# Optimization experiments

Measured on AMD Instinct MI355X. Metric: run time of the kernel, lower is better.

Reference implementation:

```python
"""Hybrid streaming-encoder trunk: DEPTH Hymba-style parallel-head-group layers.

Each layer (pre-RMSNorm before every sub-layer, plain residual adds):
  h += 0.5 * SwiGLU_1(rmsnorm(h))                      # macaron half-step FFN
  u  = rmsnorm(h); p = u @ w_in                         # ONE combined input projection
  y  = concat[ RWKV7_group(p[:, :, :RWKV_COLS]),        # RWKV-7 time mixing, 16 heads x 64
               FoX_group(p[:, :, RWKV_COLS:]) ]         # forgetting attention, 8 heads x 128
  h += y @ w_out                                        # ONE output projection
  h += 0.5 * SwiGLU_2(rmsnorm(h))                      # macaron half-step FFN
16 learned meta tokens are prepended before layer 0 and dropped after the final RMSNorm.
Both mixers are frame-causal (a frame reads only itself and earlier frames).

Inputs: x (BATCH, SEQ, D_MODEL) float32; per-layer parameters stacked on a leading
DEPTH axis; meta_tokens (N_META, D_MODEL); final_norm (D_MODEL,).
Output: (BATCH, SEQ, D_MODEL).
"""
import jax, jax.numpy as jnp
from jax import lax

D_MODEL = 2048
BATCH = 8
SEQ = 4096
DEPTH = 4

N_META = 16
D_MIX = D_MODEL
RWKV_WIDTH = D_MIX // 2
RWKV_HEAD = 64
RWKV_HEADS = RWKV_WIDTH // RWKV_HEAD
FOX_WIDTH = D_MIX - RWKV_WIDTH
FOX_HEAD = 128
FOX_HEADS = FOX_WIDTH // FOX_HEAD
W_LORA = 64
A_LORA = 64
G_LORA = 160
RWKV_COLS = 3 * RWKV_WIDTH + W_LORA + A_LORA + G_LORA
FOX_COLS = 3 * FOX_WIDTH + FOX_HEADS
D_IN = RWKV_COLS + FOX_COLS
D_FF = ((8 * D_MODEL // 3 + 255) // 256) * 256
Q_BLOCK = 128
NORM_EPS = 1e-6
LNX_EPS = 64e-5
L2_EPS = 1e-12
NEG_INF = -1e30


def rmsnorm(x, g):
    xf = x.astype(jnp.float32)
    y = xf * lax.rsqrt(jnp.mean(xf * xf, axis=-1, keepdims=True) + NORM_EPS)
    return (y * g.astype(jnp.float32)).astype(x.dtype)


def swiglu_ffn(x, w_gu, w_down):
    gate, up = jnp.split(x @ w_gu, 2, axis=-1)
    return (jax.nn.silu(gate) * up) @ w_down


def token_shift(p, mu):
    prev = jnp.pad(p, ((0, 0), (1, 0), (0, 0)))[:, :-1]
    return p + (prev - p) * mu


def rwkv7_scan(r, w, k, v, a, b):
    """All (B, L, H, N) float32. State S (B, H, N_value, N_key):
    S_t = S_{t-1} (diag(w_t) + a_t b_t^T) + v_t k_t^T ;  y_t = S_t r_t."""
    B, L, H, N = r.shape

    def step(S, inp):
        r_t, w_t, k_t, v_t, a_t, b_t = inp
        sa = jnp.einsum('bhvk,bhk->bhv', S, a_t)
        S = (S * w_t[:, :, None, :] + sa[..., None] * b_t[:, :, None, :]
             + v_t[..., None] * k_t[:, :, None, :])
        return S, jnp.einsum('bhvk,bhk->bhv', S, r_t)

    xs = tuple(jnp.swapaxes(t, 0, 1) for t in (r, w, k, v, a, b))
    S0 = jnp.zeros((B, H, N, N), jnp.float32)
    _, ys = lax.scan(step, S0, xs)
    return jnp.swapaxes(ys, 0, 1)


def rwkv7_group(p, mu, w0, w_up, a0, a_up, g_up, k_k, k_a, r_k, lnx_w, lnx_b):
    """RWKV-7 time mixing. p: (B, L, RWKV_COLS) -> (B, L, RWKV_WIDTH)."""
    B, L, _ = p.shape
    pf = token_shift(p.astype(jnp.float32), mu)
    c1 = RWKV_WIDTH
    c2, c3 = 2 * c1, 3 * c1
    c4 = c3 + W_LORA
    c5 = c4 + A_LORA
    r, k, v = pf[..., :c1], pf[..., c1:c2], pf[..., c2:c3]
    wd, ad, gd = pf[..., c3:c4], pf[..., c4:c5], pf[..., c5:]
    w_log = -jax.nn.softplus(-(w0 + jnp.tanh(wd) @ w_up)) - 0.5
    decay = jnp.exp(-jnp.exp(w_log))
    a = jax.nn.sigmoid(a0 + ad @ a_up)
    g = jax.nn.sigmoid(gd) @ g_up

    def heads(t):
        return t.reshape(B, L, RWKV_HEADS, RWKV_HEAD)

    kk = heads(k * k_k)
    kk = kk / jnp.maximum(jnp.sqrt(jnp.sum(kk * kk, axis=-1, keepdims=True)), L2_EPS)
    k = k * (1.0 + (a - 1.0) * k_a)
    rh, kh, vh, ah = heads(r), heads(k), heads(v), heads(a)
    y = rwkv7_scan(rh, heads(decay), kh, vh, -kk, kk * ah)
    mean = jnp.mean(y, axis=-1, keepdims=True)
    var = jnp.mean(jnp.square(y - mean), axis=-1, keepdims=True)
    y = ((y - mean) * lax.rsqrt(var + LNX_EPS)).reshape(B, L, RWKV_WIDTH) * lnx_w + lnx_b
    bonus = jnp.sum(rh * kh * r_k, axis=-1, keepdims=True) * vh
    out = (y + bonus.reshape(B, L, RWKV_WIDTH)) * g
    return out.astype(p.dtype)


def fox_group(p, b_f, out_gain):
    """Forgetting attention. p: (B, L, FOX_COLS) -> (B, L, FOX_WIDTH).
    logit[t, s] = q_t.k_s / sqrt(d) + sum_{s<j<=t} log f_j,  s <= t."""
    B, L, _ = p.shape
    W = FOX_WIDTH

    def heads(t):
        return jnp.transpose(t.reshape(B, L, FOX_HEADS, FOX_HEAD), (0, 2, 1, 3))

    q, k, v = heads(p[..., :W]), heads(p[..., W:2 * W]), heads(p[..., 2 * W:3 * W])
    log_f = jax.nn.log_sigmoid((p[..., 3 * W:] + b_f).astype(jnp.float32))
    c = jnp.transpose(jnp.cumsum(log_f, axis=1), (0, 2, 1))
    n_blocks = -(-L // Q_BLOCK)
    Lp = n_blocks * Q_BLOCK
    pad4 = ((0, 0), (0, 0), (0, Lp - L), (0, 0))
    q, k, v = [jnp.pad(t, pad4) for t in (q, k, v)]
    c = jnp.pad(c, ((0, 0), (0, 0), (0, Lp - L)))
    pos = jnp.arange(Lp)
    scale = FOX_HEAD ** -0.5
    outs = []
    for i in range(n_blocks):
        q0, q1 = i * Q_BLOCK, (i + 1) * Q_BLOCK
        s = jnp.einsum('bhqd,bhkd->bhqk', q[:, :, q0:q1], k[:, :, :q1]).astype(jnp.float32) * scale
        s = s + c[:, :, q0:q1, None] - c[:, :, None, :q1]
        mask = pos[None, :q1] <= pos[q0:q1, None]
        pr = jax.nn.softmax(jnp.where(mask, s, NEG_INF), axis=-1)
        outs.append(jnp.einsum('bhqk,bhkd->bhqd', pr.astype(v.dtype), v[:, :, :q1]))
    o = jnp.concatenate(outs, axis=2)[:, :, :L]
    o = jnp.transpose(o, (0, 2, 1, 3)).reshape(B, L, W)
    return rmsnorm(o, out_gain)


def setup_inputs(seed: int = 0) -> dict:
    key = jax.random.key(seed)
    ks = jax.random.split(key, 26)
    f32 = jnp.float32

    def nrm(k, shape, s):
        return jax.random.normal(k, shape, f32) * s

    def gain(k, shape):
        return 1.0 + 0.02 * jax.random.normal(k, shape, f32)

    return {
        "x": nrm(ks[0], (BATCH, SEQ, D_MODEL), 1.0),
        "meta_tokens": nrm(ks[1], (N_META, D_MODEL), 1.0),
        "ffn1_norm": gain(ks[2], (DEPTH, D_MODEL)),
        "ffn1_w_gu": nrm(ks[3], (DEPTH, D_MODEL, 2 * D_FF), D_MODEL ** -0.5),
        "ffn1_w_down": nrm(ks[4], (DEPTH, D_FF, D_MODEL), D_FF ** -0.5),
        "mix_norm": gain(ks[5], (DEPTH, D_MODEL)),
        "w_in": nrm(ks[6], (DEPTH, D_MODEL, D_IN), D_MODEL ** -0.5),
        "rwkv_mu": jax.random.uniform(ks[7], (DEPTH, RWKV_COLS), f32),
        "rwkv_w0": jax.random.uniform(ks[8], (DEPTH, RWKV_WIDTH), f32, -2.5, 0.5),
        "rwkv_w_up": nrm(ks[9], (DEPTH, W_LORA, RWKV_WIDTH), 0.5 * W_LORA ** -0.5),
        "rwkv_a0": nrm(ks[10], (DEPTH, RWKV_WIDTH), 0.1),
        "rwkv_a_up": nrm(ks[11], (DEPTH, A_LORA, RWKV_WIDTH), 0.5 * A_LORA ** -0.5),
        "rwkv_g_up": nrm(ks[12], (DEPTH, G_LORA, RWKV_WIDTH), G_LORA ** -0.5),
        "rwkv_k_k": 0.85 + nrm(ks[13], (DEPTH, RWKV_WIDTH), 0.05),
        "rwkv_k_a": 1.0 + nrm(ks[14], (DEPTH, RWKV_WIDTH), 0.05),
        "rwkv_r_k": nrm(ks[15], (DEPTH, RWKV_HEADS, RWKV_HEAD), 0.1),
        "rwkv_lnx_w": gain(ks[16], (DEPTH, RWKV_WIDTH)),
        "rwkv_lnx_b": nrm(ks[17], (DEPTH, RWKV_WIDTH), 0.02),
        "fox_b_f": jax.random.uniform(ks[18], (DEPTH, FOX_HEADS), f32, 1.0, 5.0),
        "fox_out_norm": gain(ks[19], (DEPTH, FOX_WIDTH)),
        "w_out": nrm(ks[20], (DEPTH, D_MIX, D_MODEL), D_MIX ** -0.5),
        "ffn2_norm": gain(ks[21], (DEPTH, D_MODEL)),
        "ffn2_w_gu": nrm(ks[22], (DEPTH, D_MODEL, 2 * D_FF), D_MODEL ** -0.5),
        "ffn2_w_down": nrm(ks[23], (DEPTH, D_FF, D_MODEL), D_FF ** -0.5),
        "final_norm": gain(ks[24], (D_MODEL,)),
    }


def reference(x, meta_tokens, ffn1_norm, ffn1_w_gu, ffn1_w_down, mix_norm, w_in,
              rwkv_mu, rwkv_w0, rwkv_w_up, rwkv_a0, rwkv_a_up, rwkv_g_up, rwkv_k_k,
              rwkv_k_a, rwkv_r_k, rwkv_lnx_w, rwkv_lnx_b, fox_b_f, fox_out_norm, w_out,
              ffn2_norm, ffn2_w_gu, ffn2_w_down, final_norm):
    B = x.shape[0]
    meta = jnp.broadcast_to(meta_tokens.astype(x.dtype)[None], (B, N_META, D_MODEL))
    h = jnp.concatenate([meta, x], axis=1)
    for l in range(DEPTH):
        h = h + 0.5 * swiglu_ffn(rmsnorm(h, ffn1_norm[l]), ffn1_w_gu[l], ffn1_w_down[l])
        p = rmsnorm(h, mix_norm[l]) @ w_in[l]
        y_rwkv = rwkv7_group(p[..., :RWKV_COLS], rwkv_mu[l], rwkv_w0[l], rwkv_w_up[l],
                             rwkv_a0[l], rwkv_a_up[l], rwkv_g_up[l], rwkv_k_k[l],
                             rwkv_k_a[l], rwkv_r_k[l], rwkv_lnx_w[l], rwkv_lnx_b[l])
        y_fox = fox_group(p[..., RWKV_COLS:], fox_b_f[l], fox_out_norm[l])
        h = h + jnp.concatenate([y_rwkv, y_fox], axis=-1) @ w_out[l]
        h = h + 0.5 * swiglu_ffn(rmsnorm(h, ffn2_norm[l]), ffn2_w_gu[l], ffn2_w_down[l])
    return rmsnorm(h, final_norm)[:, N_META:]
```

## Files before the change

kernel.hip:

```cpp
#include <hip/hip_runtime.h>
#include <hip/hip_bf16.h>
#include <cstdio>
#include <cstdint>

#define LAS __attribute__((address_space(3)))
namespace cfg {
constexpr int DM = 2048, NBATCH = 8, SEQ = 4096, NMETA = 16, DEPTH = 4;
constexpr int MMAIN = NBATCH * SEQ;
constexpr int MROWS = MMAIN + 256;
constexpr int DFF = 5632, NGU = 2 * DFF;
constexpr int RW = 1024, RH = 64, RNH = 16;
constexpr int FW = 1024, FH = 128, FNH = 8;
constexpr int RWKV_COLS = 3360, DIN = 6440;
constexpr int NIN = 6656;
constexpr int PRW = 3072, PSW = 512, QKVW = 3072;
constexpr int SEQP = 4160;
constexpr float NORM_EPS = 1e-6f, LNX_EPS = 64e-5f;
constexpr int NSS = 13;
constexpr size_t al256(size_t x) { return (x + 255) & ~(size_t)255; }
constexpr size_t WS_CTL = 0;
constexpr size_t CTL_BYTES = 65536;
constexpr size_t WS_SS = WS_CTL + CTL_BYTES;
constexpr size_t SS_BYTES = al256((size_t)NSS * 8 * MROWS * 4);
constexpr size_t ZERO_BYTES = CTL_BYTES + SS_BYTES;
constexpr size_t WS_SSM = WS_SS + SS_BYTES;
constexpr size_t SSM_BYTES = (size_t)NSS * 2048 * 4;
constexpr size_t WS_HMETA = WS_SSM + SSM_BYTES;
constexpr size_t WS_HB = WS_HMETA + (size_t)256 * DM * 4;
constexpr size_t WS_Y = WS_HB + (size_t)MROWS * DM * 2;
constexpr size_t WS_OVL = WS_Y + (size_t)MROWS * DM * 2;
constexpr size_t WS_ACT = WS_OVL;
constexpr size_t WS_PR = WS_OVL;
constexpr size_t WS_PS = WS_PR + (size_t)MROWS * PRW * 2;
constexpr size_t WS_QKV = WS_PS + (size_t)MROWS * PSW * 4;
constexpr size_t OVL_A = (size_t)MROWS * DFF * 2, OVL_B = (size_t)MROWS * PRW * 2 + (size_t)MROWS * PSW * 4 + (size_t)NBATCH * SEQP * QKVW * 2;
constexpr size_t WS_W = WS_OVL + al256(OVL_A > OVL_B ? OVL_A : OVL_B);
constexpr size_t W_GU = (size_t)NGU * DM * 2, W_D = (size_t)DM * DFF * 2, W_IN = (size_t)NIN * DM * 2, W_OUT = (size_t)DM * DM * 2;
constexpr size_t WO_GU1 = 0, WO_D1 = WO_GU1 + W_GU, WO_IN = WO_D1 + W_D, WO_OUT = WO_IN + W_IN, WO_GU2 = WO_OUT + W_OUT, WO_D2 = WO_GU2 + W_GU, W_LAYER = WO_D2 + W_D;
constexpr size_t WS_END = WS_W + (size_t)DEPTH * W_LAYER;
constexpr int LDS_BYTES = 147456;
constexpr int LDS_BARW = LDS_BYTES - 16;
}
__device__ __forceinline__ int ltid() { int t = (int)threadIdx.x; asm volatile("" : "+v"(t)); return t; }
__device__ __forceinline__ int lbid() { int t = (int)blockIdx.x; asm volatile("" : "+s"(t)); return t; }
__device__ __forceinline__ int lzero() { int t = 0; asm volatile("" : "+v"(t)); return t; }
namespace pg8 {
#define PG8_LAS __attribute__((address_space(3)))
typedef unsigned short bf16_t;
typedef short bf16x8 __attribute__((ext_vector_type(8)));
typedef float f32x4 __attribute__((ext_vector_type(4)));
typedef unsigned u32x4 __attribute__((ext_vector_type(4)));
constexpr int BM = 256, BK = 64, HALF = 128, HTB = HALF * BK * 2  , STAGE_BYTES = 8 * HTB, NXCD = 8, WGM = 8;

__host__ __device__ __forceinline__ int lds_byte(int r, int c) { const int st = (r >> 4) * 2 + (c >> 5), rr = r & 15, cc = c & 31, ob = rr * 64 + cc * 2; return st * 1024 + (ob ^ (((ob >> 9) & 1) << 5)); }
// ... 398 lines not shown
        float* d = P->out + (size_t)row * DM; f32x4 v[8]; float sq = 0.f;
#pragma unroll
        for (int i = 0; i < 4; ++i) { const u32x4 x = *(const u32x4*)(hb + (size_t)row * DM + i * 512 + lane * 8);
            v[2 * i] = (f32x4){__uint_as_float(x.x << 16), __uint_as_float(x.x & 0xffff0000u), __uint_as_float(x.y << 16), __uint_as_float(x.y & 0xffff0000u)};
            v[2 * i + 1] = (f32x4){__uint_as_float(x.z << 16), __uint_as_float(x.z & 0xffff0000u), __uint_as_float(x.w << 16), __uint_as_float(x.w & 0xffff0000u)}; }
#pragma unroll
        for (int i = 0; i < 8; ++i) sq += (v[i][0] * v[i][0] + v[i][1] * v[i][1]) + (v[i][2] * v[i][2] + v[i][3] * v[i][3]);
        sq = wave_sum(sq); const float rs = __builtin_amdgcn_rsqf(sq * (1.0f / 2048.0f) + NORM_EPS);
#pragma unroll
        for (int i = 0; i < 4; ++i) { const f32x4 g0 = *(const f32x4*)(g + i * 512 + lane * 8), g1 = *(const f32x4*)(g + i * 512 + lane * 8 + 4);
            *(f32x4*)(d + i * 512 + lane * 8) = v[2 * i] * rs * g0; *(f32x4*)(d + i * 512 + lane * 8 + 4) = v[2 * i + 1] * rs * g1; }
    }
}


typedef short bf16x8_t __attribute__((ext_vector_type(8)));
typedef short bf16x4_t __attribute__((ext_vector_type(4)));
namespace rk {
constexpr int RAWF = 0, RAWF_SZ = 18432, RAWH = 55296, RAWH_SZ = 6144, LXB = 73728, RS = 82944, KS = 87040, VS = 91136, KKN = 95232, ATP = 99328, RTP = 101376, BTP = 103424, KTP = 105472,
              BHT = 107520, KHT = 109568, VT = 111616, GT = 113664, AAK = 113920, RB = 114432, RKM = 114944, TINV = 115456, GG = 115968  , VF = 124160  , YR = 132352, BONP = 136448  , LDS_END = 136960;
}
template <int CTRL> __device__ __forceinline__ float dpp_f(float v) { return __builtin_bit_cast(float, __builtin_amdgcn_update_dpp(0, __builtin_bit_cast(int, v), CTRL, 0xf, 0xf, true)); }
__device__ __forceinline__ float row_sum16(float v) { v += dpp_f<0xB1>(v); v += dpp_f<0x4E>(v); v += dpp_f<0x141>(v); v += dpp_f<0x140>(v); return v; }
__device__ __forceinline__ float rdlane(float v, int l) { return __builtin_bit_cast(float, __builtin_amdgcn_readlane(__builtin_bit_cast(int, v), l)); }
__device__ __forceinline__ float wave_sum_dpp(float v) { v = row_sum16(v); return (rdlane(v, 0) + rdlane(v, 16)) + (rdlane(v, 32) + rdlane(v, 48)); }
#define RK_BAR() do { asm volatile("s_waitcnt lgkmcnt(0)" ::: "memory"); __builtin_amdgcn_s_barrier(); asm volatile("" ::: "memory"); } while (0)
__device__ __forceinline__ bf16_t bf1(float x) { return (bf16_t)(pk_bf16(x, 0.f) & 0xffffu); }
__device__ __forceinline__ bf16x4_t pack4(float a, float b, float c, float d) { u32x2 w; w.x = pk_bf16(a, b); w.y = pk_bf16(c, d); return __builtin_bit_cast(bf16x4_t, w); }
__device__ __forceinline__ float fast_sigmoid(float x) { return __builtin_amdgcn_rcpf(1.0f + __expf(-x)); }
__device__ __forceinline__ float fast_tanh(float x) { return 1.0f - 2.0f * __builtin_amdgcn_rcpf(__expf(2.0f * x) + 1.0f); }

__device__ __forceinline__ void rwkv_chunked(PP P, int l, int b, int h, LAS unsigned char* lds) {
    using namespace cfg;
    const int tid = ltid(), lane = tid & 63, wave = __builtin_amdgcn_readfirstlane(tid >> 6), n = lane & 15, g = lane >> 4;
    const bf16_t* PR = (const bf16_t*)(P->ws + WS_PR); const float* PS = (const float*)(P->ws + WS_PS); bf16_t* Y = (bf16_t*)(P->ws + WS_Y);
    const float* mu = P->in[I_MU] + l * RWKV_COLS;
    LAS float* RSm = (LAS float*)(lds + rk::RS); LAS float* KSm = (LAS float*)(lds + rk::KS); LAS float* VSm = (LAS float*)(lds + rk::VS); LAS float* KKNm = (LAS float*)(lds + rk::KKN);
    LAS bf16_t* LXB = (LAS bf16_t*)(lds + rk::LXB);
    LAS bf16_t* ATp = (LAS bf16_t*)(lds + rk::ATP); LAS bf16_t* RTp = (LAS bf16_t*)(lds + rk::RTP); LAS bf16_t* BTp = (LAS bf16_t*)(lds + rk::BTP); LAS bf16_t* KTp = (LAS bf16_t*)(lds + rk::KTP);
    LAS bf16_t* BHt = (LAS bf16_t*)(lds + rk::BHT); LAS bf16_t* KHt = (LAS bf16_t*)(lds + rk::KHT); LAS bf16_t* Vt = (LAS bf16_t*)(lds + rk::VT);
    LAS float* GTm = (LAS float*)(lds + rk::GT);
    LAS bf16_t* AAKm = (LAS bf16_t*)(lds + rk::AAK); LAS bf16_t* RBm = (LAS bf16_t*)(lds + rk::RB); LAS bf16_t* RKm = (LAS bf16_t*)(lds + rk::RKM); LAS bf16_t* TINVm = (LAS bf16_t*)(lds + rk::TINV);
    LAS float* YRm = (LAS float*)(lds + rk::YR);
    const int hj = h * 64 + lane;
    const float mur = mu[hj], muk = mu[1024 + hj], muv = mu[2048 + hj], kkw = P->in[I_KK][l * RW + hj], lnw = P->in[I_LNW][l * RW + hj], lnb = P->in[I_LNB][l * RW + hj];
    float mul[5];
#pragma unroll
    for (int q = 0; q < 5; ++q) mul[q] = (lane + 64 * q < 288) ? mu[3072 + lane + 64 * q] : 0.f;
    const int kw = wave & 3, key = 16 * kw + n, hk = h * 64 + key;
    const float w0k = P->in[I_W0][l * RW + hk], a0k = P->in[I_A0][l * RW + hk], kak = P->in[I_KA][l * RW + hk], rkk = P->in[I_RK][l * RW + hk];
    const int pp = 32 * (key >> 5) + 8 * ((key >> 2) & 3) + 4 * ((key >> 4) & 1) + (key & 3);
    bf16x8_t fA[2], fB[5];
    {
        const float* wu = P->in[I_WUP] + (size_t)l * 64 * RW + hk; const float* au = P->in[I_AUP] + (size_t)l * 64 * RW + hk; const float* gu = P->in[I_GUP] + (size_t)l * 160 * RW + hk;
#pragma unroll
        for (int s = 0; s < 5; ++s) { float v[8], u[8];
#pragma unroll
            for (int j = 0; j < 8; ++j) { const int k = 32 * s + 8 * g + j; v[j] = (wave < 4) ? (s < 2 ? au[(size_t)k * RW] : 0.f) : gu[(size_t)k * RW]; u[j] = (wave < 4 && s < 2) ? wu[(size_t)k * RW] : 0.f; }
            u32x4 w; w.x = pk_bf16(v[0], v[1]); w.y = pk_bf16(v[2], v[3]); w.z = pk_bf16(v[4], v[5]); w.w = pk_bf16(v[6], v[7]); fB[s] = __builtin_bit_cast(bf16x8_t, w);
            if (s < 2) { u32x4 x; x.x = pk_bf16(u[0], u[1]); x.y = pk_bf16(u[2], u[3]); x.z = pk_bf16(u[4], u[5]); x.w = pk_bf16(u[6], u[7]); fA[s] = __builtin_bit_cast(bf16x8_t, x); } }
    }
    f32x4 ST[4];
#pragma unroll
    for (int kb = 0; kb < 4; ++kb) ST[kb] = (f32x4){0.f, 0.f, 0.f, 0.f};
#define RK_DMA(c_) do { const int cc_ = (c_); const int row0_ = (cc_ == 0) ? MMAIN : b * SEQ + (cc_ - 1) * 16; const int bi_ = cc_ % 3; \
        _Pragma("unroll") for (int i_ = 0; i_ < 3; ++i_) { const int wp_ = wave + 8 * i_; if (wp_ < 18) { const int x_ = wp_ * 64 + lane; \
            __builtin_amdgcn_global_load_lds((const unsigned*)(PS + (size_t)(row0_ + x_ / 72) * PSW + (x_ % 72) * 4), (LAS unsigned*)(lds + rk::RAWF + bi_ * rk::RAWF_SZ + wp_ * 1024), 16, 0, 0); } } \
        if (wave < 6) { const int y_ = wave * 64 + lane; \
            __builtin_amdgcn_global_load_lds((const unsigned*)(PR + (size_t)(row0_ + y_ / 24) * PRW + ((y_ % 24) >> 3) * 1024 + h * 64 + (y_ & 7) * 8), (LAS unsigned*)(lds + rk::RAWH + bi_ * rk::RAWH_SZ + wave * 1024), 16, 0, 0); } } while (0)
#define RK_STAGE_A(ca_, t_) do { const int t = (t_); const int bc_ = (ca_) % 3, bp_ = ((ca_) + 2) % 3; \
        LAS const float* cF_ = (LAS const float*)(lds + rk::RAWF + bc_ * rk::RAWF_SZ); LAS const float* pF_ = (LAS const float*)(lds + rk::RAWF + bp_ * rk::RAWF_SZ); \
        LAS const bf16_t* cH_ = (LAS const bf16_t*)(lds + rk::RAWH + bc_ * rk::RAWH_SZ); LAS const bf16_t* pH_ = (LAS const bf16_t*)(lds + rk::RAWH + bp_ * rk::RAWH_SZ); \
        LAS const float* ctF = cF_ + t * 288; LAS const float* ptF = (t == 0) ? pF_ + 15 * 288 : cF_ + (t - 1) * 288; \
        LAS const bf16_t* ctH = cH_ + t * 192; LAS const bf16_t* ptH = (t == 0) ? pH_ + 15 * 192 : cH_ + (t - 1) * 192; \
        const float rc = bf2f(ctH[lane]), kc = bf2f(ctH[64 + lane]), vc = bf2f(ctH[128 + lane]); \
        const float rs = rc + (bf2f(ptH[lane]) - rc) * mur, ks = kc + (bf2f(ptH[64 + lane]) - kc) * muk, vs = vc + (bf2f(ptH[128 + lane]) - vc) * muv; \
        RSm[t * 64 + lane] = rs; KSm[t * 64 + lane] = ks; VSm[t * 64 + lane] = vs; \
        const float kkr = ks * kkw; const float n2 = wave_sum_dpp(kkr * kkr); KKNm[t * 64 + lane] = kkr * __builtin_amdgcn_rsqf(fmaxf(n2, 1e-24f)); \
        _Pragma("unroll") for (int q = 0; q < 5; ++q) { const int i = lane + 64 * q; if (i < 288) { const float xc = ctF[i]; const float x = xc + (ptF[i] - xc) * mul[q]; \
                LXB[t * 288 + i] = bf1(q == 0 ? fast_tanh(x) : (q == 1 ? x : fast_sigmoid(x))); } } } while (0)
#define RK_STAGE_F(cf_, t_) do { const int t = (t_); const int par_ = (cf_) & 1; const int rowF_ = ((cf_) == 0) ? MMAIN : b * SEQ + ((cf_) - 1) * 16; \
        LAS const float* Gp_ = (LAS const float*)(lds + rk::GG + par_ * 4096); LAS const float* Vp_ = (LAS const float*)(lds + rk::VF + par_ * 4096); LAS const float* Bp_ = (LAS const float*)(lds + rk::BONP + par_ * 256); \
        const float yv = YRm[t * 64 + lane]; \
        const float mean = wave_sum_dpp(yv) * (1.0f / 64.0f); const float d = yv - mean; const float var = wave_sum_dpp(d * d) * (1.0f / 64.0f); \
        const float yn = d * __builtin_amdgcn_rsqf(var + LNX_EPS) * lnw + lnb; \
        const float bonus = (Bp_[t] + Bp_[16 + t]) + (Bp_[32 + t] + Bp_[48 + t]); \
        const float o = (yn + bonus * Vp_[t * 64 + lane]) * Gp_[t * 64 + lane]; \
        if ((cf_) > 0 || b == 0) Y[(size_t)(rowF_ + t) * DM + hj] = bf1(o); } while (0)
    RK_DMA(0); RK_DMA(1);
    for (int e = tid; e < 288; e += 512) ((LAS float*)(lds + rk::RAWF + 2 * rk::RAWF_SZ))[15 * 288 + e] = 0.f;
    for (int e = tid; e < 96; e += 512) ((LAS unsigned*)(lds + rk::RAWH + 2 * rk::RAWH_SZ))[15 * 96 + e] = 0u;
    asm volatile("s_waitcnt vmcnt(0)" ::: "memory");
    RK_BAR();
    RK_STAGE_A(0, wave); RK_STAGE_A(0, wave + 8);
    RK_BAR();
#pragma unroll 1
    for (int c = 0; c < 257; ++c) {
        if (wave < 4) {
            LAS float* BONPc = (LAS float*)(lds + rk::BONP + (c & 1) * 256);
            f32x4 accW = (f32x4){0.f, 0.f, 0.f, 0.f}, accA = accW;
#pragma unroll
            for (int s = 0; s < 2; ++s) { const bf16x8_t aw = *(const LAS bf16x8_t*)(LXB + n * 288 + 32 * s + 8 * g), aa = *(const LAS bf16x8_t*)(LXB + n * 288 + 64 + 32 * s + 8 * g);
                accW = __builtin_amdgcn_mfma_f32_16x16x32_bf16(aw, fA[s], accW, 0, 0, 0); accA = __builtin_amdgcn_mfma_f32_16x16x32_bf16(aa, fB[s], accA, 0, 0, 0); }
            float lw[4], alr[4], pfx[4];
#pragma unroll
            for (int r = 0; r < 4; ++r) { lw[r] = -0.6065306597126334f * fast_sigmoid(accW[r] + w0k); alr[r] = fast_sigmoid(accA[r] + a0k); }
            pfx[0] = lw[0]; pfx[1] = pfx[0] + lw[1]; pfx[2] = pfx[1] + lw[2]; pfx[3] = pfx[2] + lw[3];
            const float t0 = __shfl(pfx[3], n), t1 = __shfl(pfx[3], n + 16), t2 = __shfl(pfx[3], n + 32), t3 = __shfl(pfx[3], n + 48);
            const float base = (g > 0 ? t0 : 0.f) + (g > 1 ? t1 : 0.f) + (g > 2 ? t2 : 0.f), lamT = (t0 + t1) + (t2 + t3);
            float bh[4], kh[4], bon[4], epos[4];
            const float eb = __expf(base), eT = __expf(lamT);
#pragma unroll
            for (int r = 0; r < 4; ++r) epos[r] = __expf(base + pfx[r]);
#pragma unroll
            for (int r = 0; r < 4; ++r) { const int t = 4 * g + r;
                const float e_pos = epos[r], e_neg = __builtin_amdgcn_rcpf(epos[r]), e_prev = (r == 0) ? eb : epos[r > 0 ? r - 1 : 0], e_hat = eT * e_neg;
                const float rs = RSm[t * 64 + key], ks = KSm[t * 64 + key], kk = KKNm[t * 64 + key];
                const float kmod = ks * (1.0f + (alr[r] - 1.0f) * kak), bb = kk * alr[r];
                ATp[t * 64 + pp] = bf1(-kk * e_prev); RTp[t * 64 + pp] = bf1(rs * e_pos); BTp[t * 64 + pp] = bf1(bb * e_neg); KTp[t * 64 + pp] = bf1(kmod * e_neg);
                bh[r] = bb * e_hat; kh[r] = kmod * e_hat; bon[r] = rs * kmod * rkk; }
            *(LAS bf16x4_t*)(BHt + key * 16 + 4 * g) = pack4(bh[0], bh[1], bh[2], bh[3]); *(LAS bf16x4_t*)(KHt + key * 16 + 4 * g) = pack4(kh[0], kh[1], kh[2], kh[3]);
#pragma unroll
            for (int r = 0; r < 4; ++r) { const float x = row_sum16(bon[r]); if (n == 0) BONPc[kw * 16 + 4 * g + r] = x; }
            if (g == 0) GTm[key] = eT;
        } else {
            LAS float* Gc = (LAS float*)(lds + rk::GG + (c & 1) * 4096); LAS float* VFc = (LAS float*)(lds + rk::VF + (c & 1) * 4096);
            f32x4 accG = (f32x4){0.f, 0.f, 0.f, 0.f};
#pragma unroll
            for (int s = 0; s < 5; ++s) { const bf16x8_t ag = *(const LAS bf16x8_t*)(LXB + n * 288 + 128 + 32 * s + 8 * g); accG = __builtin_amdgcn_mfma_f32_16x16x32_bf16(ag, fB[s], accG, 0, 0, 0); }
            float vv[4];
#pragma unroll
            for (int r = 0; r < 4; ++r) { Gc[(4 * g + r) * 64 + key] = accG[r]; vv[r] = VSm[(4 * g + r) * 64 + key]; VFc[(4 * g + r) * 64 + key] = vv[r]; }
            *(LAS bf16x4_t*)(Vt + key * 16 + 4 * g) = pack4(vv[0], vv[1], vv[2], vv[3]);
            if (c >= 1) { RK_STAGE_F(c - 1, 4 * kw); RK_STAGE_F(c - 1, 4 * kw + 1); RK_STAGE_F(c - 1, 4 * kw + 2); RK_STAGE_F(c - 1, 4 * kw + 3); }
        }
        asm volatile("s_waitcnt vmcnt(0)" ::: "memory");
        RK_BAR();
        if (c + 2 < 257) RK_DMA(c + 2);
        if (wave < 4) {
            LAS const bf16_t* X = (wave < 2) ? ATp : RTp; LAS const bf16_t* Yi = (wave & 1) ? KTp : BTp;
            f32x4 acc = (f32x4){0.f, 0.f, 0.f, 0.f};
// ... 431 lines not shown
        PP Q = launder(P); const unsigned char* wl = Q->ws + WS_W + (size_t)0 * W_LAYER;
        pg8::Gemm g{WS_PTR(const bf16_t, WS_ACT), (const bf16_t*)(wl + WO_D1), MMAIN, DM, DFF}; pg8::StaticOrder S; S.init(MMAIN, DM, (int)gridDim.x, lbid());
        pg8::EpiRes E{WS_PTR(bf16_t, WS_HB), WS_PTR(float, WS_SS) + (size_t)(1) * 8 * MROWS, 0.5f, (LAS float*)(lds + 131072)};
        pg8::gemm_phase<pg8::EpiRes, pg8::StaticOrder, true, true>(lds, g, S, E);
        skinny_res(WS_PTR(const bf16_t, WS_ACT) + (size_t)MMAIN * DFF, DFF, g.Bt, WS_PTR(bf16_t, WS_HB), WS_PTR(float, WS_SSM) + (1) * 2048, 0.5f, lds);
    }
    SEAM();
    {
        PP Q = launder(P); const unsigned char* wl = Q->ws + WS_W + (size_t)0 * W_LAYER;
        pg8::Gemm g{WS_PTR(const bf16_t, WS_HB), (const bf16_t*)(wl + WO_IN), MMAIN, NIN, DM}; pg8::StaticOrder S; S.init(MMAIN, NIN, (int)gridDim.x, lbid());
        pg8::EpiP E{WS_PTR(bf16_t, WS_PR), WS_PTR(float, WS_PS), WS_PTR(bf16_t, WS_QKV), WS_PTR(const float, WS_SS) + (size_t)(1) * 8 * MROWS, (LAS float*)(lds + 131072 + 4096)};
        pg8::gemm_phase<pg8::EpiP, pg8::StaticOrder, true, true>(lds, g, S, E);
        skinny_p(WS_PTR(const bf16_t, WS_HB), g.Bt, WS_PTR(const float, WS_SSM) + (1) * 2048, WS_PTR(bf16_t, WS_PR), WS_PTR(float, WS_PS), WS_PTR(bf16_t, WS_QKV), lds);
    }
    SEAM();
    {
        PP Q = launder(P); const int u = lbid();
        if (u < 128) { rwkv_chunked(Q, 0, u >> 4, u & 15, lds); __syncthreads(); phase_convert(launder(P), lds, 1, 2, u, 128, 21248, 21248); }
        else { fox_wg(Q, 0, u - 128, (char*)lds_raw); __syncthreads(); phase_convert(launder(P), lds, 1, 2, u - 128, 128, 0, 21248); }
    }
    SEAM();
    { PP Q = launder(P); phase_foxnorm(Q); }
    SEAM();
    {
        PP Q = launder(P); const unsigned char* wl = Q->ws + WS_W + (size_t)0 * W_LAYER;
        pg8::Gemm g{WS_PTR(const bf16_t, WS_Y), (const bf16_t*)(wl + WO_OUT), MMAIN, DM, DM}; pg8::StaticOrder S; S.init(MMAIN, DM, (int)gridDim.x, lbid());
        pg8::EpiRes E{WS_PTR(bf16_t, WS_HB), WS_PTR(float, WS_SS) + (size_t)(2) * 8 * MROWS, 1.0f, (LAS float*)(lds + 131072)};
        pg8::gemm_phase<pg8::EpiRes, pg8::StaticOrder, true, true>(lds, g, S, E);
        skinny_res(WS_PTR(const bf16_t, WS_Y) + (size_t)MMAIN * DM, DM, g.Bt, WS_PTR(bf16_t, WS_HB), WS_PTR(float, WS_SSM) + (2) * 2048, 1.0f, lds);
    }
    SEAM();
    {
        PP Q = launder(P); const unsigned char* wl = Q->ws + WS_W + (size_t)0 * W_LAYER;
        pg8::Gemm g{WS_PTR(const bf16_t, WS_HB), (const bf16_t*)(wl + WO_GU2), MMAIN, NGU, DM}; pg8::StaticOrder S; S.init(MMAIN, NGU, (int)gridDim.x, lbid());
// ... 22 lines not shown
        PP Q = launder(P); const unsigned char* wl = Q->ws + WS_W + (size_t)1 * W_LAYER;
        pg8::Gemm g{WS_PTR(const bf16_t, WS_ACT), (const bf16_t*)(wl + WO_D1), MMAIN, DM, DFF}; pg8::StaticOrder S; S.init(MMAIN, DM, (int)gridDim.x, lbid());
        pg8::EpiRes E{WS_PTR(bf16_t, WS_HB), WS_PTR(float, WS_SS) + (size_t)(4) * 8 * MROWS, 0.5f, (LAS float*)(lds + 131072)};
        pg8::gemm_phase<pg8::EpiRes, pg8::StaticOrder, true, true>(lds, g, S, E);
        skinny_res(WS_PTR(const bf16_t, WS_ACT) + (size_t)MMAIN * DFF, DFF, g.Bt, WS_PTR(bf16_t, WS_HB), WS_PTR(float, WS_SSM) + (4) * 2048, 0.5f, lds);
    }
    SEAM();
    {
        PP Q = launder(P); const unsigned char* wl = Q->ws + WS_W + (size_t)1 * W_LAYER;
        pg8::Gemm g{WS_PTR(const bf16_t, WS_HB), (const bf16_t*)(wl + WO_IN), MMAIN, NIN, DM}; pg8::StaticOrder S; S.init(MMAIN, NIN, (int)gridDim.x, lbid());
        pg8::EpiP E{WS_PTR(bf16_t, WS_PR), WS_PTR(float, WS_PS), WS_PTR(bf16_t, WS_QKV), WS_PTR(const float, WS_SS) + (size_t)(4) * 8 * MROWS, (LAS float*)(lds + 131072 + 4096)};
        pg8::gemm_phase<pg8::EpiP, pg8::StaticOrder, true, true>(lds, g, S, E);
        skinny_p(WS_PTR(const bf16_t, WS_HB), g.Bt, WS_PTR(const float, WS_SSM) + (4) * 2048, WS_PTR(bf16_t, WS_PR), WS_PTR(float, WS_PS), WS_PTR(bf16_t, WS_QKV), lds);
    }
    SEAM();
    {
        PP Q = launder(P); const int u = lbid();
        if (u < 128) { rwkv_chunked(Q, 1, u >> 4, u & 15, lds); __syncthreads(); phase_convert(launder(P), lds, 2, 3, u, 128, 21248, 21248); }
        else { fox_wg(Q, 1, u - 128, (char*)lds_raw); __syncthreads(); phase_convert(launder(P), lds, 2, 3, u - 128, 128, 0, 21248); }
    }
    SEAM();
    { PP Q = launder(P); phase_foxnorm(Q); }
    SEAM();
    {
        PP Q = launder(P); const unsigned char* wl = Q->ws + WS_W + (size_t)1 * W_LAYER;
        pg8::Gemm g{WS_PTR(const bf16_t, WS_Y), (const bf16_t*)(wl + WO_OUT), MMAIN, DM, DM}; pg8::StaticOrder S; S.init(MMAIN, DM, (int)gridDim.x, lbid());
        pg8::EpiRes E{WS_PTR(bf16_t, WS_HB), WS_PTR(float, WS_SS) + (size_t)(5) * 8 * MROWS, 1.0f, (LAS float*)(lds + 131072)};
        pg8::gemm_phase<pg8::EpiRes, pg8::StaticOrder, true, true>(lds, g, S, E);
        skinny_res(WS_PTR(const bf16_t, WS_Y) + (size_t)MMAIN * DM, DM, g.Bt, WS_PTR(bf16_t, WS_HB), WS_PTR(float, WS_SSM) + (5) * 2048, 1.0f, lds);
    }
    SEAM();
    {
        PP Q = launder(P); const unsigned char* wl = Q->ws + WS_W + (size_t)1 * W_LAYER;
        pg8::Gemm g{WS_PTR(const bf16_t, WS_HB), (const bf16_t*)(wl + WO_GU2), MMAIN, NGU, DM}; pg8::StaticOrder S; S.init(MMAIN, NGU, (int)gridDim.x, lbid());
// ... 22 lines not shown
        PP Q = launder(P); const unsigned char* wl = Q->ws + WS_W + (size_t)2 * W_LAYER;
        pg8::Gemm g{WS_PTR(const bf16_t, WS_ACT), (const bf16_t*)(wl + WO_D1), MMAIN, DM, DFF}; pg8::StaticOrder S; S.init(MMAIN, DM, (int)gridDim.x, lbid());
        pg8::EpiRes E{WS_PTR(bf16_t, WS_HB), WS_PTR(float, WS_SS) + (size_t)(7) * 8 * MROWS, 0.5f, (LAS float*)(lds + 131072)};
        pg8::gemm_phase<pg8::EpiRes, pg8::StaticOrder, true, true>(lds, g, S, E);
        skinny_res(WS_PTR(const bf16_t, WS_ACT) + (size_t)MMAIN * DFF, DFF, g.Bt, WS_PTR(bf16_t, WS_HB), WS_PTR(float, WS_SSM) + (7) * 2048, 0.5f, lds);
    }
    SEAM();
    {
        PP Q = launder(P); const unsigned char* wl = Q->ws + WS_W + (size_t)2 * W_LAYER;
        pg8::Gemm g{WS_PTR(const bf16_t, WS_HB), (const bf16_t*)(wl + WO_IN), MMAIN, NIN, DM}; pg8::StaticOrder S; S.init(MMAIN, NIN, (int)gridDim.x, lbid());
        pg8::EpiP E{WS_PTR(bf16_t, WS_PR), WS_PTR(float, WS_PS), WS_PTR(bf16_t, WS_QKV), WS_PTR(const float, WS_SS) + (size_t)(7) * 8 * MROWS, (LAS float*)(lds + 131072 + 4096)};
        pg8::gemm_phase<pg8::EpiP, pg8::StaticOrder, true, true>(lds, g, S, E);
        skinny_p(WS_PTR(const bf16_t, WS_HB), g.Bt, WS_PTR(const float, WS_SSM) + (7) * 2048, WS_PTR(bf16_t, WS_PR), WS_PTR(float, WS_PS), WS_PTR(bf16_t, WS_QKV), lds);
    }
    SEAM();
    {
        PP Q = launder(P); const int u = lbid();
        if (u < 128) { rwkv_chunked(Q, 2, u >> 4, u & 15, lds); __syncthreads(); phase_convert(launder(P), lds, 3, 4, u, 128, 21248, 21248); }
        else { fox_wg(Q, 2, u - 128, (char*)lds_raw); __syncthreads(); phase_convert(launder(P), lds, 3, 4, u - 128, 128, 0, 21248); }
    }
    SEAM();
    { PP Q = launder(P); phase_foxnorm(Q); }
    SEAM();
    {
        PP Q = launder(P); const unsigned char* wl = Q->ws + WS_W + (size_t)2 * W_LAYER;
        pg8::Gemm g{WS_PTR(const bf16_t, WS_Y), (const bf16_t*)(wl + WO_OUT), MMAIN, DM, DM}; pg8::StaticOrder S; S.init(MMAIN, DM, (int)gridDim.x, lbid());
        pg8::EpiRes E{WS_PTR(bf16_t, WS_HB), WS_PTR(float, WS_SS) + (size_t)(8) * 8 * MROWS, 1.0f, (LAS float*)(lds + 131072)};
        pg8::gemm_phase<pg8::EpiRes, pg8::StaticOrder, true, true>(lds, g, S, E);
        skinny_res(WS_PTR(const bf16_t, WS_Y) + (size_t)MMAIN * DM, DM, g.Bt, WS_PTR(bf16_t, WS_HB), WS_PTR(float, WS_SSM) + (8) * 2048, 1.0f, lds);
    }
    SEAM();
    {
        PP Q = launder(P); const unsigned char* wl = Q->ws + WS_W + (size_t)2 * W_LAYER;
        pg8::Gemm g{WS_PTR(const bf16_t, WS_HB), (const bf16_t*)(wl + WO_GU2), MMAIN, NGU, DM}; pg8::StaticOrder S; S.init(MMAIN, NGU, (int)gridDim.x, lbid());
// ... 21 lines not shown
    {
        PP Q = launder(P); const unsigned char* wl = Q->ws + WS_W + (size_t)3 * W_LAYER;
        pg8::Gemm g{WS_PTR(const bf16_t, WS_ACT), (const bf16_t*)(wl + WO_D1), MMAIN, DM, DFF}; pg8::StaticOrder S; S.init(MMAIN, DM, (int)gridDim.x, lbid());
        pg8::EpiRes E{WS_PTR(bf16_t, WS_HB), WS_PTR(float, WS_SS) + (size_t)(10) * 8 * MROWS, 0.5f, (LAS float*)(lds + 131072)};
        pg8::gemm_phase<pg8::EpiRes, pg8::StaticOrder, true, true>(lds, g, S, E);
        skinny_res(WS_PTR(const bf16_t, WS_ACT) + (size_t)MMAIN * DFF, DFF, g.Bt, WS_PTR(bf16_t, WS_HB), WS_PTR(float, WS_SSM) + (10) * 2048, 0.5f, lds);
    }
    SEAM();
    {
        PP Q = launder(P); const unsigned char* wl = Q->ws + WS_W + (size_t)3 * W_LAYER;
        pg8::Gemm g{WS_PTR(const bf16_t, WS_HB), (const bf16_t*)(wl + WO_IN), MMAIN, NIN, DM}; pg8::StaticOrder S; S.init(MMAIN, NIN, (int)gridDim.x, lbid());
        pg8::EpiP E{WS_PTR(bf16_t, WS_PR), WS_PTR(float, WS_PS), WS_PTR(bf16_t, WS_QKV), WS_PTR(const float, WS_SS) + (size_t)(10) * 8 * MROWS, (LAS float*)(lds + 131072 + 4096)};
        pg8::gemm_phase<pg8::EpiP, pg8::StaticOrder, true, true>(lds, g, S, E);
        skinny_p(WS_PTR(const bf16_t, WS_HB), g.Bt, WS_PTR(const float, WS_SSM) + (10) * 2048, WS_PTR(bf16_t, WS_PR), WS_PTR(float, WS_PS), WS_PTR(bf16_t, WS_QKV), lds);
    }
    SEAM();
    {
        PP Q = launder(P); const int u = lbid();
        if (u < 128) { rwkv_chunked(Q, 3, u >> 4, u & 15, lds); }
        else { fox_wg(Q, 3, u - 128, (char*)lds_raw);  }
    }
    SEAM();
    { PP Q = launder(P); phase_foxnorm(Q); }
    SEAM();
    {
        PP Q = launder(P); const unsigned char* wl = Q->ws + WS_W + (size_t)3 * W_LAYER;
        pg8::Gemm g{WS_PTR(const bf16_t, WS_Y), (const bf16_t*)(wl + WO_OUT), MMAIN, DM, DM}; pg8::StaticOrder S; S.init(MMAIN, DM, (int)gridDim.x, lbid());
        pg8::EpiRes E{WS_PTR(bf16_t, WS_HB), WS_PTR(float, WS_SS) + (size_t)(11) * 8 * MROWS, 1.0f, (LAS float*)(lds + 131072)};
        pg8::gemm_phase<pg8::EpiRes, pg8::StaticOrder, true, true>(lds, g, S, E);
        skinny_res(WS_PTR(const bf16_t, WS_Y) + (size_t)MMAIN * DM, DM, g.Bt, WS_PTR(bf16_t, WS_HB), WS_PTR(float, WS_SSM) + (11) * 2048, 1.0f, lds);
// ... 42 lines not shown
```

Before: 22.63 ms.

## Precompute RWKV LoRA token-shift activations in a separate grid-wide phase

Adds a new persistent-kernel phase that computes the token-shifted, tanh/identity/sigmoid-activated LoRA inputs for all rows in parallel across the whole grid and writes them as bf16 to a new workspace buffer. The RWKV chunked scan then DMAs these precomputed bf16 values instead of raw fp32 columns, dropping the per-step activation work from its serial critical path and halving that DMA's size. It also adjusts the phase_convert split between RWKV and FoX workgroups to reflect the lighter RWKV load. The cost is an extra grid-wide barrier per layer plus an extra global write and read of the intermediate buffer.

After: 22.49 ms. No clear change (-0.6%).

```diff
diff --git a/kernel.hip b/kernel.hip
--- a/kernel.hip
+++ b/kernel.hip
@@ -37,7 +37,8 @@
 constexpr size_t WS_W = WS_OVL + al256(OVL_A > OVL_B ? OVL_A : OVL_B);
 constexpr size_t W_GU = (size_t)NGU * DM * 2, W_D = (size_t)DM * DFF * 2, W_IN = (size_t)NIN * DM * 2, W_OUT = (size_t)DM * DM * 2;
 constexpr size_t WO_GU1 = 0, WO_D1 = WO_GU1 + W_GU, WO_IN = WO_D1 + W_D, WO_OUT = WO_IN + W_IN, WO_GU2 = WO_OUT + W_OUT, WO_D2 = WO_GU2 + W_GU, W_LAYER = WO_D2 + W_D;
-constexpr size_t WS_END = WS_W + (size_t)DEPTH * W_LAYER;
+constexpr size_t WS_LXG = WS_W + (size_t)DEPTH * W_LAYER;
+constexpr size_t WS_END = WS_LXG + (size_t)MROWS * 320 * 2;
 constexpr int LDS_BYTES = 147456;
 constexpr int LDS_BARW = LDS_BYTES - 16;
 }
@@ -466,6 +467,28 @@
 }
 
 
+__device__ __forceinline__ void phase_lx(PP P, int l) {
+    using namespace cfg;
+    const int lane = ltid() & 63, gw = lbid() * 8 + (ltid() >> 6), nw = gridDim.x * 8;
+    const float* PS = (const float*)(P->ws + WS_PS); bf16_t* LXG = (bf16_t*)(P->ws + WS_LXG); const float* mu = P->in[I_MU] + l * RWKV_COLS + 3072;
+    if (lane < 36) {
+        const f32x4 m0 = *(const f32x4*)(mu + lane * 8), m1 = *(const f32x4*)(mu + lane * 8 + 4);
+#pragma unroll 4
+        for (int row = gw; row < MMAIN + NMETA; row += nw) {
+            int prev; if (row >= MMAIN) prev = (row == MMAIN) ? -1 : row - 1; else prev = ((row & (SEQ - 1)) == 0) ? MMAIN + NMETA - 1 : row - 1;
+            const f32x4 c0 = *(const f32x4*)(PS + (size_t)row * PSW + lane * 8), c1 = *(const f32x4*)(PS + (size_t)row * PSW + lane * 8 + 4);
+            f32x4 p0 = (f32x4){0.f, 0.f, 0.f, 0.f}, p1 = p0; if (prev >= 0) { p0 = *(const f32x4*)(PS + (size_t)prev * PSW + lane * 8); p1 = *(const f32x4*)(PS + (size_t)prev * PSW + lane * 8 + 4); }
+            float x[8];
+#pragma unroll
+            for (int j = 0; j < 4; ++j) { x[j] = c0[j] + (p0[j] - c0[j]) * m0[j]; x[4 + j] = c1[j] + (p1[j] - c1[j]) * m1[j]; }
+#pragma unroll
+            for (int j = 0; j < 8; ++j) x[j] = lane < 8 ? 1.0f - 2.0f * __builtin_amdgcn_rcpf(__expf(2.0f * x[j]) + 1.0f) : (lane < 16 ? x[j] : __builtin_amdgcn_rcpf(1.0f + __expf(-x[j])));
+            u32x4 w; w.x = pk_bf16(x[0], x[1]); w.y = pk_bf16(x[2], x[3]); w.z = pk_bf16(x[4], x[5]); w.w = pk_bf16(x[6], x[7]);
+            *(u32x4*)(LXG + (size_t)row * 320 + lane * 8) = w;
+        }
+    }
+}
+
 typedef short bf16x8_t __attribute__((ext_vector_type(8)));
 typedef short bf16x4_t __attribute__((ext_vector_type(4)));
 namespace rk {
@@ -486,9 +509,8 @@
     using namespace cfg;
     const int tid = ltid(), lane = tid & 63, wave = __builtin_amdgcn_readfirstlane(tid >> 6), n = lane & 15, g = lane >> 4;
     const bf16_t* PR = (const bf16_t*)(P->ws + WS_PR); const float* PS = (const float*)(P->ws + WS_PS); bf16_t* Y = (bf16_t*)(P->ws + WS_Y);
-    const float* mu = P->in[I_MU] + l * RWKV_COLS;
+    const float* mu = P->in[I_MU] + l * RWKV_COLS; const bf16_t* LXGp = (const bf16_t*)(P->ws + WS_LXG);
     LAS float* RSm = (LAS float*)(lds + rk::RS); LAS float* KSm = (LAS float*)(lds + rk::KS); LAS float* VSm = (LAS float*)(lds + rk::VS); LAS float* KKNm = (LAS float*)(lds + rk::KKN);
-    LAS bf16_t* LXB = (LAS bf16_t*)(lds + rk::LXB);
     LAS bf16_t* ATp = (LAS bf16_t*)(lds + rk::ATP); LAS bf16_t* RTp = (LAS bf16_t*)(lds + rk::RTP); LAS bf16_t* BTp = (LAS bf16_t*)(lds + rk::BTP); LAS bf16_t* KTp = (LAS bf16_t*)(lds + rk::KTP);
     LAS bf16_t* BHt = (LAS bf16_t*)(lds + rk::BHT); LAS bf16_t* KHt = (LAS bf16_t*)(lds + rk::KHT); LAS bf16_t* Vt = (LAS bf16_t*)(lds + rk::VT);
     LAS float* GTm = (LAS float*)(lds + rk::GT);
@@ -516,8 +538,8 @@
 #pragma unroll
     for (int kb = 0; kb < 4; ++kb) ST[kb] = (f32x4){0.f, 0.f, 0.f, 0.f};
 #define RK_DMA(c_) do { const int cc_ = (c_); const int row0_ = (cc_ == 0) ? MMAIN : b * SEQ + (cc_ - 1) * 16; const int bi_ = cc_ % 3; \
-        _Pragma("unroll") for (int i_ = 0; i_ < 3; ++i_) { const int wp_ = wave + 8 * i_; if (wp_ < 18) { const int x_ = wp_ * 64 + lane; \
-            __builtin_amdgcn_global_load_lds((const unsigned*)(PS + (size_t)(row0_ + x_ / 72) * PSW + (x_ % 72) * 4), (LAS unsigned*)(lds + rk::RAWF + bi_ * rk::RAWF_SZ + wp_ * 1024), 16, 0, 0); } } \
+        _Pragma("unroll") for (int i_ = 0; i_ < 2; ++i_) { const int wp_ = (i_ == 0) ? wave : 8; if (i_ == 0 || wave == 6) { const int x_ = wp_ * 64 + lane; \
+            __builtin_amdgcn_global_load_lds((const unsigned*)(LXGp + (size_t)(row0_ + x_ / 36) * 320 + (x_ % 36) * 8), (LAS unsigned*)(lds + rk::RAWF + (cc_ & 1) * rk::RAWF_SZ + wp_ * 1024), 16, 0, 0); } } \
         if (wave < 6) { const int y_ = wave * 64 + lane; \
             __builtin_amdgcn_global_load_lds((const unsigned*)(PR + (size_t)(row0_ + y_ / 24) * PRW + ((y_ % 24) >> 3) * 1024 + h * 64 + (y_ & 7) * 8), (LAS unsigned*)(lds + rk::RAWH + bi_ * rk::RAWH_SZ + wave * 1024), 16, 0, 0); } } while (0)
 #define RK_STAGE_A(ca_, t_) do { const int t = (t_); const int bc_ = (ca_) % 3, bp_ = ((ca_) + 2) % 3; \
@@ -528,9 +550,7 @@
         const float rc = bf2f(ctH[lane]), kc = bf2f(ctH[64 + lane]), vc = bf2f(ctH[128 + lane]); \
         const float rs = rc + (bf2f(ptH[lane]) - rc) * mur, ks = kc + (bf2f(ptH[64 + lane]) - kc) * muk, vs = vc + (bf2f(ptH[128 + lane]) - vc) * muv; \
         RSm[t * 64 + lane] = rs; KSm[t * 64 + lane] = ks; VSm[t * 64 + lane] = vs; \
-        const float kkr = ks * kkw; const float n2 = wave_sum_dpp(kkr * kkr); KKNm[t * 64 + lane] = kkr * __builtin_amdgcn_rsqf(fmaxf(n2, 1e-24f)); \
-        _Pragma("unroll") for (int q = 0; q < 5; ++q) { const int i = lane + 64 * q; if (i < 288) { const float xc = ctF[i]; const float x = xc + (ptF[i] - xc) * mul[q]; \
-                LXB[t * 288 + i] = bf1(q == 0 ? fast_tanh(x) : (q == 1 ? x : fast_sigmoid(x))); } } } while (0)
+        const float kkr = ks * kkw; const float n2 = wave_sum_dpp(kkr * kkr); KKNm[t * 64 + lane] = kkr * __builtin_amdgcn_rsqf(fmaxf(n2, 1e-24f)); } while (0)
 #define RK_STAGE_F(cf_, t_) do { const int t = (t_); const int par_ = (cf_) & 1; const int rowF_ = ((cf_) == 0) ? MMAIN : b * SEQ + ((cf_) - 1) * 16; \
         LAS const float* Gp_ = (LAS const float*)(lds + rk::GG + par_ * 4096); LAS const float* Vp_ = (LAS const float*)(lds + rk::VF + par_ * 4096); LAS const float* Bp_ = (LAS const float*)(lds + rk::BONP + par_ * 256); \
         const float yv = YRm[t * 64 + lane]; \
@@ -540,7 +560,6 @@
         const float o = (yn + bonus * Vp_[t * 64 + lane]) * Gp_[t * 64 + lane]; \
         if ((cf_) > 0 || b == 0) Y[(size_t)(rowF_ + t) * DM + hj] = bf1(o); } while (0)
     RK_DMA(0); RK_DMA(1);
-    for (int e = tid; e < 288; e += 512) ((LAS float*)(lds + rk::RAWF + 2 * rk::RAWF_SZ))[15 * 288 + e] = 0.f;
     for (int e = tid; e < 96; e += 512) ((LAS unsigned*)(lds + rk::RAWH + 2 * rk::RAWH_SZ))[15 * 96 + e] = 0u;
     asm volatile("s_waitcnt vmcnt(0)" ::: "memory");
     RK_BAR();
@@ -549,7 +568,7 @@
 #pragma unroll 1
     for (int c = 0; c < 257; ++c) {
         if (wave < 4) {
-            LAS float* BONPc = (LAS float*)(lds + rk::BONP + (c & 1) * 256);
+            LAS float* BONPc = (LAS float*)(lds + rk::BONP + (c & 1) * 256); LAS const bf16_t* LXB = (LAS const bf16_t*)(lds + rk::RAWF + (c & 1) * rk::RAWF_SZ);
             f32x4 accW = (f32x4){0.f, 0.f, 0.f, 0.f}, accA = accW;
 #pragma unroll
             for (int s = 0; s < 2; ++s) { const bf16x8_t aw = *(const LAS bf16x8_t*)(LXB + n * 288 + 32 * s + 8 * g), aa = *(const LAS bf16x8_t*)(LXB + n * 288 + 64 + 32 * s + 8 * g);
@@ -576,7 +595,7 @@
             for (int r = 0; r < 4; ++r) { const float x = row_sum16(bon[r]); if (n == 0) BONPc[kw * 16 + 4 * g + r] = x; }
             if (g == 0) GTm[key] = eT;
         } else {
-            LAS float* Gc = (LAS float*)(lds + rk::GG + (c & 1) * 4096); LAS float* VFc = (LAS float*)(lds + rk::VF + (c & 1) * 4096);
+            LAS float* Gc = (LAS float*)(lds + rk::GG + (c & 1) * 4096); LAS float* VFc = (LAS float*)(lds + rk::VF + (c & 1) * 4096); LAS const bf16_t* LXB = (LAS const bf16_t*)(lds + rk::RAWF + (c & 1) * rk::RAWF_SZ);
             f32x4 accG = (f32x4){0.f, 0.f, 0.f, 0.f};
 #pragma unroll
             for (int s = 0; s < 5; ++s) { const bf16x8_t ag = *(const LAS bf16x8_t*)(LXB + n * 288 + 128 + 32 * s + 8 * g); accG = __builtin_amdgcn_mfma_f32_16x16x32_bf16(ag, fB[s], accG, 0, 0, 0); }
@@ -1038,10 +1057,12 @@
         skinny_p(WS_PTR(const bf16_t, WS_HB), g.Bt, WS_PTR(const float, WS_SSM) + (1) * 2048, WS_PTR(bf16_t, WS_PR), WS_PTR(float, WS_PS), WS_PTR(bf16_t, WS_QKV), lds);
     }
     SEAM();
+    { PP Q = launder(P); phase_lx(Q, 0); }
+    SEAM();
     {
         PP Q = launder(P); const int u = lbid();
-        if (u < 128) { rwkv_chunked(Q, 0, u >> 4, u & 15, lds); __syncthreads(); phase_convert(launder(P), lds, 1, 2, u, 128, 21248, 21248); }
-        else { fox_wg(Q, 0, u - 128, (char*)lds_raw); __syncthreads(); phase_convert(launder(P), lds, 1, 2, u - 128, 128, 0, 21248); }
+        if (u < 128) { rwkv_chunked(Q, 0, u >> 4, u & 15, lds); __syncthreads(); phase_convert(launder(P), lds, 1, 2, u, 128, 17024, 21248); }
+        else { fox_wg(Q, 0, u - 128, (char*)lds_raw); __syncthreads(); phase_convert(launder(P), lds, 1, 2, u - 128, 128, 0, 17024); }
     }
     SEAM();
     { PP Q = launder(P); phase_foxnorm(Q); }
@@ -1094,10 +1115,12 @@
         skinny_p(WS_PTR(const bf16_t, WS_HB), g.Bt, WS_PTR(const float, WS_SSM) + (4) * 2048, WS_PTR(bf16_t, WS_PR), WS_PTR(float, WS_PS), WS_PTR(bf16_t, WS_QKV), lds);
     }
     SEAM();
+    { PP Q = launder(P); phase_lx(Q, 1); }
+    SEAM();
     {
         PP Q = launder(P); const int u = lbid();
-        if (u < 128) { rwkv_chunked(Q, 1, u >> 4, u & 15, lds); __syncthreads(); phase_convert(launder(P), lds, 2, 3, u, 128, 21248, 21248); }
-        else { fox_wg(Q, 1, u - 128, (char*)lds_raw); __syncthreads(); phase_convert(launder(P), lds, 2, 3, u - 128, 128, 0, 21248); }
+        if (u < 128) { rwkv_chunked(Q, 1, u >> 4, u & 15, lds); __syncthreads(); phase_convert(launder(P), lds, 2, 3, u, 128, 17024, 21248); }
+        else { fox_wg(Q, 1, u - 128, (char*)lds_raw); __syncthreads(); phase_convert(launder(P), lds, 2, 3, u - 128, 128, 0, 17024); }
     }
     SEAM();
     { PP Q = launder(P); phase_foxnorm(Q); }
@@ -1150,10 +1173,12 @@
         skinny_p(WS_PTR(const bf16_t, WS_HB), g.Bt, WS_PTR(const float, WS_SSM) + (7) * 2048, WS_PTR(bf16_t, WS_PR), WS_PTR(float, WS_PS), WS_PTR(bf16_t, WS_QKV), lds);
     }
     SEAM();
+    { PP Q = launder(P); phase_lx(Q, 2); }
+    SEAM();
     {
         PP Q = launder(P); const int u = lbid();
-        if (u < 128) { rwkv_chunked(Q, 2, u >> 4, u & 15, lds); __syncthreads(); phase_convert(launder(P), lds, 3, 4, u, 128, 21248, 21248); }
-        else { fox_wg(Q, 2, u - 128, (char*)lds_raw); __syncthreads(); phase_convert(launder(P), lds, 3, 4, u - 128, 128, 0, 21248); }
+        if (u < 128) { rwkv_chunked(Q, 2, u >> 4, u & 15, lds); __syncthreads(); phase_convert(launder(P), lds, 3, 4, u, 128, 17024, 21248); }
+        else { fox_wg(Q, 2, u - 128, (char*)lds_raw); __syncthreads(); phase_convert(launder(P), lds, 3, 4, u - 128, 128, 0, 17024); }
     }
     SEAM();
     { PP Q = launder(P); phase_foxnorm(Q); }
@@ -1205,6 +1230,8 @@
         pg8::gemm_phase<pg8::EpiP, pg8::StaticOrder, true, true>(lds, g, S, E);
         skinny_p(WS_PTR(const bf16_t, WS_HB), g.Bt, WS_PTR(const float, WS_SSM) + (10) * 2048, WS_PTR(bf16_t, WS_PR), WS_PTR(float, WS_PS), WS_PTR(bf16_t, WS_QKV), lds);
     }
+    SEAM();
+    { PP Q = launder(P); phase_lx(Q, 3); }
     SEAM();
     {
         PP Q = launder(P); const int u = lbid();
```
